# Performance work log

Hardware: AMD Instinct MI355X
Metric: run time of the kernel (lower is better)

Reference implementation:

```python
import math
import jax
import jax.numpy as jnp
from jax import lax

D_MODEL = 1024
BATCH = 2
SEQ = 8192
DEPTH = 4

GRID_W = 64
CTX_LEN = 256
D_MIX = D_MODEL
W_GROUP = D_MIX // 4
EPS = 1e-6
CONV_W = 3
ROPE_BASE = 10000.0

ML_HEADS = 4
ML_DH = W_GROUP // ML_HEADS
ML_CHUNK = 64

MLA_HEADS = 4
MLA_NOPE = 64
MLA_ROPE = 32
MLA_V = W_GROUP // MLA_HEADS
MLA_Q_LORA = 256
MLA_KV_LORA = 128
ATTN_BLOCK = 128

SSD_HEADDIM = 64
SSD_HEADS = W_GROUP // SSD_HEADDIM
SSD_GROUPS = 2
SSD_STATE = 128
SSD_CHUNK = 64

S5_GROUP = 16
S5_NGROUPS = W_GROUP // S5_GROUP
S5_STATE = 64

D_FF = 2816

ML_COLS = 4 * W_GROUP + 4 * ML_HEADS
MLA_COLS = MLA_Q_LORA + MLA_KV_LORA + MLA_ROPE
SSD_COLS = 2 * W_GROUP + 2 * SSD_GROUPS * SSD_STATE + 2 * SSD_HEADS
S5_COLS = W_GROUP
P_IN = ML_COLS + MLA_COLS + SSD_COLS + S5_COLS
SPLIT_IN = (ML_COLS, ML_COLS + MLA_COLS, ML_COLS + MLA_COLS + SSD_COLS)


def rmsnorm(x, g):
    x32 = x.astype(jnp.float32)
    y = x32 * lax.rsqrt(jnp.mean(x32 * x32, axis=-1, keepdims=True) + EPS)
    return (y * g.astype(jnp.float32)).astype(x.dtype)


def modulate(h, shift, scale):
    return h * (1 + scale) + shift


def dwconv(x, w, b=None):
    pad = (CONV_W - 1) // 2
    y = lax.conv_general_dilated(x, w[:, None, :].astype(x.dtype), window_strides=(1,),
                                 padding=((pad, pad),), dimension_numbers=('NWC', 'WIO', 'NWC'),
                                 feature_group_count=x.shape[-1])
    return y if b is None else y + b


def axial_rope_tables(n_tokens, dim):
    rows = n_tokens // GRID_W
    row = jnp.broadcast_to(jnp.arange(rows)[:, None], (rows, GRID_W)).reshape(-1).astype(jnp.float32)
    col = jnp.broadcast_to(jnp.arange(GRID_W)[None, :], (rows, GRID_W)).reshape(-1).astype(jnp.float32)
    n_freq = dim // 4
    inv = ROPE_BASE ** (-jnp.arange(n_freq, dtype=jnp.float32) / n_freq)
    ang = jnp.concatenate([row[:, None] * inv, col[:, None] * inv], axis=-1)
    return jnp.cos(ang), jnp.sin(ang)


def apply_rope(x, cos, sin):
    x1, x2 = jnp.split(x.astype(jnp.float32), 2, axis=-1)
    cs, sn = cos[:, None, :], sin[:, None, :]
    return jnp.concatenate([x1 * cs - x2 * sn, x1 * sn + x2 * cs], axis=-1).astype(x.dtype)


def mlstm_chunked(q, k, v, ig, lf, state):
    bsz, nh, T, dh = q.shape
    nc = T // ML_CHUNK

    def to_chunks(a):
        return jnp.moveaxis(a.reshape(a.shape[:2] + (nc, ML_CHUNK) + a.shape[3:]), 2, 0)

    mask = jnp.tril(jnp.ones((ML_CHUNK, ML_CHUNK), dtype=bool))

    def step(carry, blk):
        C, n, m = carry
        qb, kb, vb, ib, fb = blk
        b = jnp.cumsum(fb, axis=-1)
        dmat = jnp.where(mask, b[..., :, None] - b[..., None, :] + ib[..., None, :], -jnp.inf)
        inter = b + m[..., None]
        m_t = jnp.maximum(inter, jnp.max(dmat, axis=-1))
        w_inter = jnp.exp(inter - m_t)
        s = jnp.einsum('bhtd,bhsd->bhts', qb, kb) * jnp.exp(dmat - m_t[..., None])
        num = jnp.einsum('bhts,bhse->bhte', s, vb) + w_inter[..., None] * jnp.einsum('bhtd,bhde->bhte', qb, C)
        den = jnp.sum(s, axis=-1) + w_inter * jnp.einsum('bhtd,bhd->bht', qb, n)
        h = num / jnp.maximum(jnp.abs(den), jnp.exp(-m_t))[..., None]
        b_last = b[..., -1]
        w_log = b_last[..., None] - b + ib
        m_new = jnp.maximum(b_last + m, jnp.max(w_log, axis=-1))
        decay = jnp.exp(b_last + m - m_new)
        w_s = jnp.exp(w_log - m_new[..., None])
        C = decay[..., None, None] * C + jnp.einsum('bhs,bhsd,bhse->bhde', w_s, kb, vb)
        n = decay[..., None] * n + jnp.einsum('bhs,bhsd->bhd', w_s, kb)
        return (C, n, m_new), h

    state, h = lax.scan(step, state, tuple(to_chunks(a) for a in (q, k, v, ig, lf)))
    return jnp.moveaxis(h, 0, 2).reshape(bsz, nh, T, dh), state


def mlstm_mixer(pc, pl, gate_bias, norm_g):
    def prep(p):
        q, k, v, o, g = jnp.split(p, [W_GROUP, 2 * W_GROUP, 3 * W_GROUP, 4 * W_GROUP], axis=-1)
        bsz, T = p.shape[:2]

        def heads(a):
            return jnp.moveaxis(a.astype(jnp.float32).reshape(bsz, T, ML_HEADS, ML_DH), 2, 1)

        g = jnp.moveaxis(g.astype(jnp.float32).reshape(bsz, T, 4, ML_HEADS) + gate_bias, 1, 3)
        return heads(q), heads(k) * ML_DH ** -0.5, heads(v), o, g

    qc, kc, vc, oc, gc = prep(pc)
    ql, kl, vl, ol, gl = prep(pl)
    bsz = pl.shape[0]
    zero = (jnp.zeros((bsz, ML_HEADS, ML_DH, ML_DH), jnp.float32),
            jnp.zeros((bsz, ML_HEADS, ML_DH), jnp.float32),
            jnp.zeros((bsz, ML_HEADS), jnp.float32))
    flip = lambda a: jnp.flip(a, axis=2)
    hc_sum, hl_sum = 0.0, 0.0
    for d in range(2):
        ctx_args = (qc, kc, vc, gc[:, 2 * d], jax.nn.log_sigmoid(gc[:, 2 * d + 1]))
        lat_args = (ql, kl, vl, gl[:, 2 * d], jax.nn.log_sigmoid(gl[:, 2 * d + 1]))
        if d == 1:
            ctx_args = tuple(flip(a) for a in ctx_args)
            lat_args = tuple(flip(a) for a in lat_args)
        hc, st = mlstm_chunked(*ctx_args, zero)
        hl, _ = mlstm_chunked(*lat_args, st)
        if d == 1:
            hc, hl = flip(hc), flip(hl)
        hc_sum = hc_sum + hc
        hl_sum = hl_sum + hl

    def out(h, o):
        bsz_, _, T, _ = h.shape
        h = rmsnorm(jnp.moveaxis(h, 1, 2), norm_g.reshape(ML_HEADS, ML_DH)).reshape(bsz_, T, W_GROUP)
        return (h * jax.nn.sigmoid(o.astype(jnp.float32))).astype(o.dtype)

    return out(hc_sum, oc), out(hl_sum, ol)


def mla_mixer(pc, pl, q_norm, kv_norm, w_uq, w_ukv, cos, sin):
    scale = (MLA_NOPE + MLA_ROPE) ** -0.5

    def project(p, rotate):
        cq, ckv, kr = jnp.split(p, [MLA_Q_LORA, MLA_Q_LORA + MLA_KV_LORA], axis=-1)
        bsz, T = p.shape[:2]
        q = (rmsnorm(cq, q_norm) @ w_uq).reshape(bsz, T, MLA_HEADS, MLA_NOPE + MLA_ROPE)
        kv = (rmsnorm(ckv, kv_norm) @ w_ukv).reshape(bsz, T, MLA_HEADS, MLA_NOPE + MLA_V)
        q_nope, q_rope = jnp.split(q, [MLA_NOPE], axis=-1)
        k_nope, v = jnp.split(kv, [MLA_NOPE], axis=-1)
        kr = kr[:, :, None, :]
        if rotate:
            q_rope = apply_rope(q_rope, cos, sin)
            kr = apply_rope(kr, cos, sin)
        q = jnp.concatenate([q_nope, q_rope], axis=-1)
        k = jnp.concatenate([k_nope, jnp.broadcast_to(kr, k_nope.shape[:-1] + (MLA_ROPE,))], axis=-1)
        return q, k, v

    def attend(q, k, v):
        s = jnp.einsum('bqhd,bkhd->bhqk', q, k).astype(jnp.float32) * scale
        p = jax.nn.softmax(s, axis=-1).astype(v.dtype)
        return jnp.einsum('bhqk,bkhd->bqhd', p, v)

    qc, kc, vc = project(pc, False)
    ql, kl, vl = project(pl, True)
    bsz, Tc = pc.shape[:2]
    T = pl.shape[1]
    yc = attend(qc, kc, vc).reshape(bsz, Tc, W_GROUP)
    k_all = jnp.concatenate([kl, kc], axis=1)
    v_all = jnp.concatenate([vl, vc], axis=1)
    nb = T // ATTN_BLOCK
    qb = jnp.moveaxis(ql.reshape(bsz, nb, ATTN_BLOCK, MLA_HEADS, MLA_NOPE + MLA_ROPE), 1, 0)
    yl = lax.map(lambda qq: attend(qq, k_all, v_all), qb)
    yl = jnp.moveaxis(yl, 0, 1).reshape(bsz, T, W_GROUP)
    return yc, yl


def ssd_chunked(q, k, v, la, S):
    bsz, nh, T, _ = q.shape
    nc = T // SSD_CHUNK

    def to_chunks(a):
        return jnp.moveaxis(a.reshape(a.shape[:2] + (nc, SSD_CHUNK) + a.shape[3:]), 2, 0)

    mask = jnp.tril(jnp.ones((SSD_CHUNK, SSD_CHUNK), dtype=bool))

    def step(S, blk):
        qb, kb, vb, lb = blk
        cs = jnp.cumsum(lb, axis=-1)
        decay = jnp.exp(jnp.where(mask, cs[..., :, None] - cs[..., None, :], -jnp.inf))
        y = jnp.einsum('bhts,bhsp->bhtp', jnp.einsum('bhtn,bhsn->bhts', qb, kb) * decay, vb) \
            + jnp.exp(cs)[..., None] * jnp.einsum('bhtn,bhnp->bhtp', qb, S)
        w_s = jnp.exp(cs[..., -1:] - cs)
        S = jnp.exp(cs[..., -1])[..., None, None] * S + jnp.einsum('bhs,bhsn,bhsp->bhnp', w_s, kb, vb)
        return S, y

    S, y = lax.scan(step, S, tuple(to_chunks(a) for a in (q, k, v, la)))
    return jnp.moveaxis(y, 0, 2).reshape(bsz, nh, T, v.shape[-1]), S


def ssd_mixer(pc, pl, conv_w, conv_b, a_log, dt_bias, d_skip, norm_g):
    gn = SSD_GROUPS * SSD_STATE
    rep = SSD_HEADS // SSD_GROUPS

    def prep(p):
        z, xbc, dt = jnp.split(p, [W_GROUP, 2 * W_GROUP + 2 * gn], axis=-1)
        xbc = jax.nn.silu(dwconv(xbc, conv_w, conv_b)).astype(jnp.float32)
        xs, bm, cm = jnp.split(xbc, [W_GROUP, W_GROUP + gn], axis=-1)
        bsz, T = p.shape[:2]
        xs = jnp.moveaxis(xs.reshape(bsz, T, SSD_HEADS, SSD_HEADDIM), 2, 1)
        bm = jnp.repeat(jnp.moveaxis(bm.reshape(bsz, T, SSD_GROUPS, SSD_STATE), 2, 1), rep, axis=1)
        cm = jnp.repeat(jnp.moveaxis(cm.reshape(bsz, T, SSD_GROUPS, SSD_STATE), 2, 1), rep, axis=1)
        dt = jax.nn.softplus(dt.astype(jnp.float32).reshape(bsz, T, 2, SSD_HEADS) + dt_bias)
        return z, xs, bm, cm, jnp.moveaxis(dt, 1, 3)

    zc, xc, bc, cc, dtc = prep(pc)
    zl, xl, bl, cl, dtl = prep(pl)
    bsz = pl.shape[0]
    zero = jnp.zeros((bsz, SSD_HEADS, SSD_STATE, SSD_HEADDIM), jnp.float32)
    flip = lambda a: jnp.flip(a, axis=2)
    yc = d_skip[:, None, None] * xc
    yl = d_skip[:, None, None] * xl
    for d in range(2):
        A = -jnp.exp(a_log[d])[:, None]
        ctx_args = (cc, bc * dtc[:, d, ..., None], xc, dtc[:, d] * A)
        lat_args = (cl, bl * dtl[:, d, ..., None], xl, dtl[:, d] * A)
        if d == 1:
            ctx_args = tuple(flip(a) for a in ctx_args)
            lat_args = tuple(flip(a) for a in lat_args)
        hc, S = ssd_chunked(*ctx_args, zero)
        hl, _ = ssd_chunked(*lat_args, S)
        if d == 1:
            hc, hl = flip(hc), flip(hl)
        yc = yc + hc
        yl = yl + hl

    def out(y, z):
        bsz_, _, T, _ = y.shape
        y = jnp.moveaxis(y, 1, 2).reshape(bsz_, T, W_GROUP)
        return rmsnorm(y * jax.nn.silu(z.astype(jnp.float32)), norm_g).astype(z.dtype)

# ... rest of the reference not shown
```

## Files before the change

kernel.hip:

```cpp
#include <hip/hip_runtime.h>
#include <hip/hip_cooperative_groups.h>
#include <cstdio>
#include <cstdint>
namespace cg = cooperative_groups;

#ifndef PROBE_MASK
#define PROBE_MASK 63
#endif
#ifndef ZERO_FILL
#define ZERO_FILL 0
#endif
#ifndef MULTI_LAUNCH
#define MULTI_LAUNCH 0
#endif

typedef unsigned short bf16_t;
typedef short bf16x8 __attribute__((ext_vector_type(8)));
typedef float f32x4 __attribute__((ext_vector_type(4)));
typedef unsigned u32x4 __attribute__((ext_vector_type(4)));
typedef unsigned u32x2 __attribute__((ext_vector_type(2)));
#define DI __device__ __forceinline__
#define MFMA16(a, b, c) __builtin_amdgcn_mfma_f32_16x16x32_bf16((a), (b), (c), 0, 0, 0)

constexpr int NB = 2, T = 8192, TC = 256, NL = 4;
// ... 9 lines not shown
                 SZ_WGLU = (size_t)NL * 256 * 256 * 2, SZ_WOUT = (size_t)NL * 1024 * 1024 * 2, SZ_WUP = (size_t)NL * 5632 * 1024 * 2,
                 SZ_WDN = (size_t)NL * 1024 * 2816 * 2, SZ_MOD = (size_t)NL * 3 * 6144 * 4, SZ_CTX = (size_t)512 * 1024 * 4,
                 SZ_HY = (size_t)NROW * 1024 * 2, SZ_GML = (size_t)NROW * 16 * 4, SZ_DTR = (size_t)NROW * 8 * 4, SZ_SSQ = (size_t)NROW * 4 * 4,
                 SZ_QRAW = (size_t)NROW * 384 * 2, SZ_KH = (size_t)NB * 4 * TALL * 64 * 2 + (size_t)NB * TALL * 32 * 2, SZ_VT = (size_t)NB * 4 * 64 * TALL * 2,
                 SZ_S5S = (size_t)NB * 16 * 2 * NCH * 128 * 4, SZ_MLM = (size_t)16 * NCH * 32 * 4, SZ_SSA = (size_t)16 * NCH * 32 * 4,
                 SZ_P = (size_t)NROW * PINP * 2, SZ_MLS = (size_t)16 * NCH * 4160 * 4, SZ_SSDS = (size_t)16 * NCH * 8192 * 4;
constexpr size_t OFF_WIN = 0, OFF_WUQ = OFF_WIN + SZ_WIN, OFF_WUKV = OFF_WUQ + SZ_WUQ, OFF_WGLU = OFF_WUKV + SZ_WUKV,
                 OFF_WOUT = OFF_WGLU + SZ_WGLU, OFF_WUP = OFF_WOUT + SZ_WOUT, OFF_WDN = OFF_WUP + SZ_WUP, OFF_MOD = OFF_WDN + SZ_WDN,
                 OFF_CTX = OFF_MOD + SZ_MOD, OFF_HY = OFF_CTX + SZ_CTX, OFF_GML = OFF_HY + SZ_HY, OFF_DTR = OFF_GML + SZ_GML,
                 OFF_SSQ = OFF_DTR + SZ_DTR, OFF_QRAW = OFF_SSQ + SZ_SSQ, OFF_KH = OFF_QRAW + SZ_QRAW, OFF_VT = OFF_KH + SZ_KH,
                 OFF_S5S = OFF_VT + SZ_VT, OFF_MLM = OFF_S5S + SZ_S5S, OFF_SSA = OFF_MLM + SZ_MLM,
                 OFF_R = ((OFF_SSA + SZ_SSA + 255) / 256) * 256, OFF_P = OFF_R, OFF_MLS = OFF_P + SZ_P, OFF_SSDS = OFF_MLS + SZ_MLS,
                 WS_NEED = OFF_SSDS + SZ_SSDS;
static_assert((size_t)NROW * 5632 * 2 <= SZ_P + SZ_MLS + SZ_SSDS, "UG overlay");

constexpr size_t OFF_KR = OFF_KH + (size_t)NB * 4 * TALL * 64 * 2;
constexpr size_t OFF_YG = ((WS_NEED + 255) / 256) * 256;
constexpr size_t OFF_BAR = OFF_YG + (size_t)NROW * 256 * 2;
struct Params {
  const float *x, *c, *ctx, *c_ctx, *w_mod, *b_mod, *norm1, *norm2, *w_in, *ml_gate_bias, *ml_norm, *mla_q_norm, *mla_kv_norm,
      *mla_w_uq, *mla_w_ukv, *ssd_conv_w, *ssd_conv_b, *ssd_a_log, *ssd_dt_bias, *ssd_d, *ssd_norm, *s5_a_re, *s5_a_im, *s5_log_dt,
      *s5_b_re, *s5_b_im, *s5_c_re, *s5_c_im, *s5_d, *s5_w_glu, *w_out, *ffn_w_up, *ffn_conv_w, *ffn_w_down, *final_norm;
  float* xb;
  char* ws;
  int ph_lo, ph_hi;
};

typedef __bf16 hbf16x2 __attribute__((ext_vector_type(2)));
typedef float f32x2 __attribute__((ext_vector_type(2)));
DI bf16_t f2bf(float x) { return __builtin_bit_cast(bf16_t, (__bf16)x); }
DI float bf2f(bf16_t v) { return __uint_as_float(((unsigned)v) << 16); }
DI unsigned pack2(float lo, float hi) { f32x2 v = {lo, hi}; return __builtin_bit_cast(unsigned, __builtin_convertvector(v, hbf16x2)); }
DI float bflo(unsigned w) { return __uint_as_float(w << 16); }
DI float bfhi(unsigned w) { return __uint_as_float(w & 0xffff0000u); }
DI float silu_f(float x) { return x / (1.f + __expf(-x)); }
DI float sigm_f(float x) { return 1.f / (1.f + __expf(-x)); }
DI float softplus_f(float x) { return fmaxf(x, 0.f) + log1pf(__expf(-fabsf(x))); }
DI float logsigm_f(float x) { return fminf(x, 0.f) - log1pf(__expf(-fabsf(x))); }
DI float gelu_tanh_f(float x) { float u = 0.7978845608f * (x + 0.044715f * x * x * x); return x * sigm_f(2.f * u); }
DI float wave_sum(float v) { for (int o = 32; o; o >>= 1) v += __shfl_xor(v, o); return v; }
DI float wave_max(float v) { for (int o = 32; o; o >>= 1) v = fmaxf(v, __shfl_xor(v, o)); return v; }
DI float wave_incl_scan(float v, int lane) { for (int o = 1; o < 64; o <<= 1) { float t = __shfl_up(v, o); if (lane >= o) v += t; } return v; }
DI float red16_max(float v) { v = fmaxf(v, __shfl_xor(v, 1)); v = fmaxf(v, __shfl_xor(v, 2)); v = fmaxf(v, __shfl_xor(v, 4)); v = fmaxf(v, __shfl_xor(v, 8)); return v; }
DI float red16_sum(float v) { v += __shfl_xor(v, 1); v += __shfl_xor(v, 2); v += __shfl_xor(v, 4); v += __shfl_xor(v, 8); return v; }
DI bf16x8 ld_frag(const bf16_t* p) { return *(const bf16x8*)p; }
DI bf16x8 mk_frag(unsigned a, unsigned b, unsigned c, unsigned d) { u32x4 u = {a, b, c, d}; return __builtin_bit_cast(bf16x8, u); }
DI bf16x8 frag_from_f32(const float* p, float sgn) {
  float4 a = *(const float4*)p, b = *(const float4*)(p + 4);
  return mk_frag(pack2(a.x * sgn, a.y * sgn), pack2(a.z * sgn, a.w * sgn), pack2(b.x * sgn, b.y * sgn), pack2(b.z * sgn, b.w * sgn));
}
DI int ltid() { int t = threadIdx.x; asm volatile("" : "+v"(t)); return t; }
DI int row_of(int b, int part, int t) { return part ? NLAT + b * TC + t : b * T + t; }

DI void tr_tile(const float* __restrict__ src, int K, int N, bf16_t* __restrict__ dst, const float* gain, int glo, int ghi, int tk, int tn, float* tile) {
  const int tid = ltid(), c4 = tid & 15, rq = tid >> 4;
  const bool vec = (N & 3) == 0;
#pragma unroll
  for (int rr = 0; rr < 4; ++rr) {
    const int r = rr * 16 + rq, k = tk * 64 + r, n = tn * 64 + c4 * 4;
    float4 v;
    if (vec && n + 3 < N) v = *(const float4*)(src + (size_t)k * N + n);
    else { v.x = n < N ? src[(size_t)k * N + n] : 0.f; v.y = n + 1 < N ? src[(size_t)k * N + n + 1] : 0.f; v.z = n + 2 < N ? src[(size_t)k * N + n + 2] : 0.f; v.w = n + 3 < N ? src[(size_t)k * N + n + 3] : 0.f; }
    if (gain && k >= glo && k < ghi) { const float g = gain[k - glo]; v.x *= g; v.y *= g; v.z *= g; v.w *= g; }
    *(float4*)(tile + r * 68 + c4 * 4) = v;
  }
  __syncthreads();
#pragma unroll
  for (int q = 0; q < 2; ++q) {
    const int id = tid + 256 * q, n = id >> 3, k0 = (id & 7) * 8;
    u32x4 o;
    o.x = pack2(tile[(k0 + 0) * 68 + n], tile[(k0 + 1) * 68 + n]); o.y = pack2(tile[(k0 + 2) * 68 + n], tile[(k0 + 3) * 68 + n]);
    o.z = pack2(tile[(k0 + 4) * 68 + n], tile[(k0 + 5) * 68 + n]); o.w = pack2(tile[(k0 + 6) * 68 + n], tile[(k0 + 7) * 68 + n]);
    *(u32x4*)(dst + (size_t)(tn * 64 + n) * K + tk * 64 + k0) = o;
  }
  __syncthreads();
}

constexpr int TR_PER_LAYER = 3128, P0_TR = NL * TR_PER_LAYER, P0_MOD = NL * 96, P0_CPX = NLAT * 1024 / 4096, P0_CPC = 512 * 1024 / 4096;
constexpr int P0_ZERO = (int)((WS_NEED - OFF_HY + 65535) / 65536);
constexpr int P0_ITEMS = P0_TR + P0_MOD + P0_CPX + P0_CPC + (ZERO_FILL ? P0_ZERO : 0);

DI void p0_item(const Params& p, int item, char* smem) {
  const int tid = ltid();
  if (item < P0_MOD) {
    const int l = item / 96, cb = item % 96, cl = tid & 63, kq = tid >> 6;
    float* sv = (float*)smem;
    float* red = sv + 3072;
    for (int i = tid; i < 1024; i += 256) { sv[i] = silu_f(p.c[i]); sv[1024 + i] = silu_f(p.c[1024 + i]); sv[2048 + i] = silu_f(p.c_ctx[i]); }
    __syncthreads();
    const int col = cb * 64 + cl; const float* W = p.w_mod + (size_t)l * 1024 * 6144 + col;
    float a0 = 0.f, a1 = 0.f, a2 = 0.f;
#pragma unroll 16
    for (int k = kq * 256; k < kq * 256 + 256; ++k) { const float w = W[(size_t)k * 6144]; a0 += sv[k] * w; a1 += sv[1024 + k] * w; a2 += sv[2048 + k] * w; }
    red[(kq * 3 + 0) * 64 + cl] = a0; red[(kq * 3 + 1) * 64 + cl] = a1; red[(kq * 3 + 2) * 64 + cl] = a2;
    __syncthreads();
    if (tid < 192) {
      const int s = tid >> 6; const float bm = p.b_mod[l * 6144 + col];
      const float v = red[(0 * 3 + s) * 64 + cl] + red[(1 * 3 + s) * 64 + cl] + red[(2 * 3 + s) * 64 + cl] + red[(3 * 3 + s) * 64 + cl] + bm;
      ((float*)(p.ws + OFF_MOD))[(size_t)(l * 3 + s) * 6144 + col] = v;
    }
    __syncthreads();
    return;
  }
  item -= P0_MOD;
  if (item < P0_TR) {
    const int l = item / TR_PER_LAYER; int t = item % TR_PER_LAYER; float* tile = (float*)smem;
    if (t < 704) { tr_tile(p.w_in + (size_t)l * 1024 * 2744, 1024, 2744, (bf16_t*)(p.ws + OFF_WIN) + (size_t)l * 2816 * 1024, nullptr, 0, 0, t / 44, t % 44, tile); return; }
    t -= 704;
    if (t < 24) { tr_tile(p.mla_w_uq + (size_t)l * 256 * 384, 256, 384, (bf16_t*)(p.ws + OFF_WUQ) + (size_t)l * 384 * 256, p.mla_q_norm + l * 256, 0, 256, t / 6, t % 6, tile); return; }
    t -= 24;
    if (t < 16) { tr_tile(p.mla_w_ukv + (size_t)l * 128 * 512, 128, 512, (bf16_t*)(p.ws + OFF_WUKV) + (size_t)l * 512 * 128, p.mla_kv_norm + l * 128, 0, 128, t / 8, t % 8, tile); return; }
    t -= 16;
    if (t < 16) { tr_tile(p.s5_w_glu + (size_t)l * 256 * 256, 256, 256, (bf16_t*)(p.ws + OFF_WGLU) + (size_t)l * 256 * 256, nullptr, 0, 0, t / 4, t % 4, tile); return; }
    t -= 16;
    if (t < 256) { tr_tile(p.w_out + (size_t)l * 1024 * 1024, 1024, 1024, (bf16_t*)(p.ws + OFF_WOUT) + (size_t)l * 1024 * 1024, p.ssd_norm + l * 256, 512, 768, t / 16, t % 16, tile); return; }
    t -= 256;
    if (t < 1408) { tr_tile(p.ffn_w_up + (size_t)l * 1024 * 5632, 1024, 5632, (bf16_t*)(p.ws + OFF_WUP) + (size_t)l * 5632 * 1024, nullptr, 0, 0, t / 88, t % 88, tile); return; }
    t -= 1408;
    tr_tile(p.ffn_w_down + (size_t)l * 2816 * 1024, 2816, 1024, (bf16_t*)(p.ws + OFF_WDN) + (size_t)l * 1024 * 2816, nullptr, 0, 0, t / 16, t % 16, tile);
    return;
  }
  item -= P0_TR;
  if (item >= P0_CPX + P0_CPC) {
    item -= P0_CPX + P0_CPC;
    char* z = p.ws + OFF_HY + (size_t)item * 65536;
    const size_t lim = WS_NEED - OFF_HY - (size_t)item * 65536;
    for (int i = 0; i < 16; ++i) { const size_t o = (size_t)(i * 256 + tid) * 16; if (o < lim) *(u32x4*)(z + o) = (u32x4){0u, 0u, 0u, 0u}; }
    return;
  }
  const float* src; float* dst;
  if (item < P0_CPX) { src = p.x + (size_t)item * 4096; dst = p.xb + (size_t)item * 4096; }
  else { item -= P0_CPX; src = p.ctx + (size_t)item * 4096; dst = (float*)(p.ws + OFF_CTX) + (size_t)item * 4096; }
  for (int i = 0; i < 4; ++i) { const int o = (i * 256 + tid) * 4; *(float4*)(dst + o) = *(const float4*)(src + o); }
}

DI void norm_item(const Params& p, int l, int which, int item) {
  const int lane = ltid() & 63, w = __builtin_amdgcn_readfirstlane(ltid() >> 6), row = item * 4 + w;
  const float* x = row < NLAT ? p.xb + (size_t)row * 1024 : (const float*)(p.ws + OFF_CTX) + (size_t)(row - NLAT) * 1024;
  float4 v[4]; float ss = 0.f;
#pragma unroll
  for (int i = 0; i < 4; ++i) { v[i] = *(const float4*)(x + (i * 64 + lane) * 4); ss += v[i].x * v[i].x + v[i].y * v[i].y + v[i].z * v[i].z + v[i].w * v[i].w; }
  ss = wave_sum(ss);
  const float rstd = rsqrtf(ss * (1.f / 1024.f) + 1e-6f);
  const int s = row < NLAT ? row / T : 2;
  const float* g = (which ? p.norm2 : p.norm1) + l * 1024;
  const float* md = (const float*)(p.ws + OFF_MOD) + (size_t)(l * 3 + s) * 6144 + (which ? 3072 : 0);
  bf16_t* H = (bf16_t*)(p.ws + OFF_HY) + (size_t)row * 1024;
#pragma unroll
  for (int i = 0; i < 4; ++i) {
    const int k = (i * 64 + lane) * 4;
    const float4 g4 = *(const float4*)(g + k), sh = *(const float4*)(md + k), sc = *(const float4*)(md + 1024 + k);
    u32x2 o; o.x = pack2(v[i].x * rstd * g4.x * (1.f + sc.x) + sh.x, v[i].y * rstd * g4.y * (1.f + sc.y) + sh.y);
    o.y = pack2(v[i].z * rstd * g4.z * (1.f + sc.z) + sh.z, v[i].w * rstd * g4.w * (1.f + sc.w) + sh.w);
    *(u32x2*)(H + k) = o;
  }
}

DI u32x4 scale_bf8(u32x4 q, float s) {
  q.x = pack2(bflo(q.x) * s, bfhi(q.x) * s); q.y = pack2(bflo(q.y) * s, bfhi(q.y) * s);
  q.z = pack2(bflo(q.z) * s, bfhi(q.z) * s); q.w = pack2(bflo(q.w) * s, bfhi(q.w) * s); return q;
}
#define GEMM_STEP(AR, BR, KT)                                                                                         \
  {                                                                                                                   \
    if (AMODE == 1 && (KT) >= 8 && (KT) < 12) {                                                                       \
      _Pragma("unroll") for (int i = 0; i < 4; ++i) AR[i] = scale_bf8(AR[i], rs[i]);                                  \
    }                                                                                                                 \
    _Pragma("unroll") for (int i = 0; i < 4; ++i) { *(u32x4*)(As + (r0 + 32 * i) * 72 + cc * 8) = AR[i]; *(u32x4*)(Bs + (r0 + 32 * i) * 72 + cc * 8) = BR[i]; } \
    __syncthreads();                                                                                                  \
    if ((KT) + 2 < nk) {                                                                                              \
      _Pragma("unroll") for (int i = 0; i < 4; ++i) { AR[i] = *(const u32x4*)(ap + i * astep + ((KT) + 2) * 64); BR[i] = *(const u32x4*)(bp + i * bstep + ((KT) + 2) * 64); } \
    }                                                                                                                 \
    __builtin_amdgcn_sched_barrier(0);                                                                                \
    _Pragma("unroll") for (int ks = 0; ks < 2; ++ks) {                                                                \
      bf16x8 af[4], bfr[4];                                                                                           \
      _Pragma("unroll") for (int i = 0; i < 4; ++i) { af[i] = ld_frag(As + (64 * wm + 16 * i + l15) * 72 + ks * 32 + g4 * 8); bfr[i] = ld_frag(Bs + (64 * wn + 16 * i + l15) * 72 + ks * 32 + g4 * 8); } \
      _Pragma("unroll") for (int i = 0; i < 4; ++i)                                                                   \
        _Pragma("unroll") for (int j = 0; j < 4; ++j) acc[i][j] = MFMA16(bfr[j], af[i], acc[i][j]);                   \
    }                                                                                                                 \
    __syncthreads();                                                                                                  \
  }
template <int AMODE, int STAGE, class Epi>
DI void gemm_tile(const bf16_t* __restrict__ A, int lda, const bf16_t* __restrict__ Bt, int ldb, int K, int m0, int n0, char* smem, const float* ssq, Epi epi) {
  bf16_t* As = (bf16_t*)smem; bf16_t* Bs = As + 128 * 72;
  const int tid = ltid(), lane = tid & 63, w = __builtin_amdgcn_readfirstlane(tid >> 6), wm = w >> 1, wn = w & 1, l15 = lane & 15, g4 = lane >> 4;
  u32x4 ar0[4], br0[4], ar1[4], br1[4]; float rs[4];
  const int r0 = tid >> 3, cc = tid & 7;
  const bf16_t* ap = A + (size_t)(m0 + r0) * lda + cc * 8;
  const bf16_t* bp = Bt + (size_t)(n0 + r0) * ldb + cc * 8;
  const size_t astep = (size_t)32 * lda, bstep = (size_t)32 * ldb;
  if (AMODE == 1) {
#pragma unroll
    for (int i = 0; i < 4; ++i) { const float* q = ssq + (m0 + r0 + 32 * i); rs[i] = rsqrtf((q[0] + q[NROW] + q[2 * NROW] + q[3 * NROW]) * (1.f / 256.f) + 1e-6f); }
  }
  f32x4 acc[4][4];
#pragma unroll
  for (int i = 0; i < 4; ++i)
#pragma unroll
    for (int j = 0; j < 4; ++j) acc[i][j] = (f32x4){0.f, 0.f, 0.f, 0.f};
  const int nk = K >> 6;
#pragma unroll
  for (int i = 0; i < 4; ++i) { ar0[i] = *(const u32x4*)(ap + i * astep); br0[i] = *(const u32x4*)(bp + i * bstep); }
#pragma unroll
  for (int i = 0; i < 4; ++i) { ar1[i] = *(const u32x4*)(ap + i * astep + 64); br1[i] = *(const u32x4*)(bp + i * bstep + 64); }
  for (int kt = 0; kt < nk; kt += 2) {
    GEMM_STEP(ar0, br0, kt)
    GEMM_STEP(ar1, br1, kt + 1)
  }
  if (STAGE == 2) {
    float* Tf = (float*)smem;
#pragma unroll
    for (int h = 0; h < 2; ++h) {
      if (wm == h) {
#pragma unroll
        for (int i = 0; i < 4; ++i)
#pragma unroll
          for (int j = 0; j < 4; ++j) *(f32x4*)(Tf + (16 * i + l15) * 132 + 64 * wn + 16 * j + 4 * g4) = acc[i][j];
      }
      __syncthreads();
#pragma unroll
      for (int q = 0; q < 8; ++q) { const int id = tid + 256 * q, r = id >> 5, c = id & 31; epi(m0 + 64 * h + r, n0 + c * 4, *(const f32x4*)(Tf + r * 132 + c * 4)); }
      __syncthreads();
    }
    return;
  }
#pragma unroll
  for (int i = 0; i < 4; ++i)
#pragma unroll
    for (int j = 0; j < 4; ++j) epi(m0 + 64 * wm + 16 * i + l15, n0 + 64 * wn + 16 * j + 4 * g4, acc[i][j]);
}

DI void store_bf4(bf16_t* dst, f32x4 v) { u32x2 o; o.x = pack2(v[0], v[1]); o.y = pack2(v[2], v[3]); *(u32x2*)dst = o; }

DI void gemm_in_item(const Params& p, int l, int item, char* smem) {
  const int mt = item / 22, nt = item % 22;
  bf16_t* P = (bf16_t*)(p.ws + OFF_P); float* GML = (float*)(p.ws + OFF_GML); float* DTR = (float*)(p.ws + OFF_DTR);
  bf16_t* Ts = (bf16_t*)smem;
  const int m0 = mt * 128, n0 = nt * 128;
  gemm_tile<0, 0>((const bf16_t*)(p.ws + OFF_HY), 1024, (const bf16_t*)(p.ws + OFF_WIN) + (size_t)l * 2816 * 1024, 1024, 1024, mt * 128, nt * 128, smem, nullptr,
               [&](int row, int col, f32x4 v) {
                 store_bf4(Ts + (row - m0) * 136 + (col - n0), v);
                 if (col >= 1024 && col < 1040) *(f32x4*)(GML + (size_t)row * 16 + (col - 1024)) = v;
                 if (col >= 2480 && col < 2488) *(f32x4*)(DTR + (size_t)row * 8 + (col - 2480)) = v;
               });
  __syncthreads();
  { const int tid = ltid();
#pragma unroll
    for (int i = 0; i < 8; ++i) { const int id = tid + 256 * i, r = id >> 4, c = id & 15; *(u32x4*)(P + (size_t)(m0 + r) * PINP + n0 + c * 8) = *(const u32x4*)(Ts + r * 136 + c * 8); } }
  __syncthreads();
}

DI void tile_rstd(const bf16_t* P, int m0, int col0, int ncols, float* rst) {
  const int tid = ltid(), r = tid >> 1, hf = tid & 1, n = ncols >> 1;
  const bf16_t* src = P + (size_t)(m0 + r) * PINP + col0 + hf * n;
  float ss = 0.f;
  for (int c = 0; c < n; c += 8) { const u32x4 q = *(const u32x4*)(src + c);
    ss += bflo(q.x) * bflo(q.x) + bfhi(q.x) * bfhi(q.x) + bflo(q.y) * bflo(q.y) + bfhi(q.y) * bfhi(q.y) + bflo(q.z) * bflo(q.z) + bfhi(q.z) * bfhi(q.z) + bflo(q.w) * bflo(q.w) + bfhi(q.w) * bfhi(q.w); }
// ... 635 lines not shown
        cf[ks] = frag_from_f32(src, k < 64 ? 1.f : -1.f);
      }
#pragma unroll
      for (int blk = 0; blk < 4; ++blk) {
        asm volatile("s_waitcnt lgkmcnt(0)" ::: "memory");
#pragma unroll 4
        for (int st = 0; st < 16; ++st) {
          const int step = blk * 16 + st, s = dir ? 63 - step : step;
          s5_step(q, us, s, xr, xi);
          xs[(s & 15) * 136 + lane] = f2bf(xr); xs[(s & 15) * 136 + 64 + lane] = f2bf(xi);
        }
        asm volatile("s_waitcnt lgkmcnt(0)" ::: "memory");
        f32x4 a = {0.f, 0.f, 0.f, 0.f};
#pragma unroll
        for (int ks = 0; ks < 4; ++ks) a = MFMA16(ld_frag(xs + l15 * 136 + ks * 32 + g4 * 8), cf[ks], a);
        const int ib = dir ? 3 - blk : blk;
        yt[ib] += a;
      }
    }
#pragma unroll
    for (int ib = 0; ib < 4; ++ib)
#pragma unroll
      for (int j = 0; j < 4; ++j) {
        const int tok = 16 * ib + 4 * g4 + j, ch = g * 16 + l15;
        const float u = bf2f(P[(size_t)(row0 + tok) * PINP + C_S5 + ch]);
        YG[(size_t)(row0 + tok) * 256 + ch] = f2bf(gelu_tanh_f(yt[ib][j] + p.s5_d[l * 256 + ch] * u));
      }
  }
  __syncthreads();
}
DI void glu_item(const Params& p, int l, int item, char* smem) {
  const int mt = item >> 1, nt = item & 1;
  const bf16_t* YG = (const bf16_t*)(p.ws + OFF_YG); bf16_t* Y = (bf16_t*)(p.ws + OFF_HY);
  gemm_tile<0, 0>(YG, 256, (const bf16_t*)(p.ws + OFF_WGLU) + (size_t)l * 256 * 256, 256, 256, mt * 128, nt * 128, smem, nullptr,
                  [&](int row, int col, f32x4 v) {
                    const u32x2 yv = *(const u32x2*)(YG + (size_t)row * 256 + col);
                    f32x4 o; o[0] = bflo(yv.x) * sigm_f(v[0]); o[1] = bfhi(yv.x) * sigm_f(v[1]); o[2] = bflo(yv.y) * sigm_f(v[2]); o[3] = bfhi(yv.y) * sigm_f(v[3]);
                    store_bf4(Y + (size_t)row * 1024 + 768 + col, o);
                  });
}

DI void outproj_item(const Params& p, int l, int item, char* smem) {
  const int mt = item >> 3, nt = item & 7;
  const float* MOD = (const float*)(p.ws + OFF_MOD);
  gemm_tile<1, 2>((const bf16_t*)(p.ws + OFF_HY), 1024, (const bf16_t*)(p.ws + OFF_WOUT) + (size_t)l * 1024 * 1024, 1024, 1024, mt * 128, nt * 128, smem, (const float*)(p.ws + OFF_SSQ),
               [&](int row, int col, f32x4 v) {
                 const int s = row < NLAT ? row / T : 2;
                 const f32x4 gt = *(const f32x4*)(MOD + (size_t)(l * 3 + s) * 6144 + 2048 + col);
                 float* xp = row < NLAT ? p.xb + (size_t)row * 1024 + col : (float*)(p.ws + OFF_CTX) + (size_t)(row - NLAT) * 1024 + col;
                 *(f32x4*)xp = *(f32x4*)xp + gt * v;
               });
}
DI void ffnup_item(const Params& p, int l, int item, char* smem) {
  const int mt = item / 44, nt = item % 44;
  bf16_t* UG = (bf16_t*)(p.ws + OFF_R);
  bf16_t* Ts = (bf16_t*)smem;
  const int m0 = mt * 128, n0 = nt * 128;
  gemm_tile<0, 0>((const bf16_t*)(p.ws + OFF_HY), 1024, (const bf16_t*)(p.ws + OFF_WUP) + (size_t)l * 5632 * 1024, 1024, 1024, mt * 128, nt * 128, smem, nullptr,
               [&](int row, int col, f32x4 v) { store_bf4(Ts + (row - m0) * 136 + (col - n0), v); });
  __syncthreads();
  { const int tid = ltid();
#pragma unroll
    for (int i = 0; i < 8; ++i) { const int id = tid + 256 * i, r = id >> 4, c = id & 15; *(u32x4*)(UG + (size_t)(m0 + r) * 5632 + n0 + c * 8) = *(const u32x4*)(Ts + r * 136 + c * 8); } }
  __syncthreads();
}
DI void act_item(const Params& p, int l, int item) {
  bf16_t* UG = (bf16_t*)(p.ws + OFF_R);
  const float* cw = p.ffn_conv_w + (size_t)l * 3 * DFF;
  for (int i = 0; i < 11; ++i) {
    const int id = ltid() + 256 * i, r = id / 352, cc = id % 352, row = item * 8 + r, k = cc * 8;
    int t, tl; if (row < NLAT) { t = row % T; tl = T; } else { t = (row - NLAT) % TC; tl = TC; }
    bf16_t* up = UG + (size_t)row * 5632 + k; const bf16_t* gp = up + DFF;
    const u32x4 z = {0u, 0u, 0u, 0u};
    const u32x4 u = *(const u32x4*)up, g0 = *(const u32x4*)gp, gm = t > 0 ? *(const u32x4*)(gp - 5632) : z, gn = t < tl - 1 ? *(const u32x4*)(gp + 5632) : z;
    const float uf[8] = {bflo(u.x), bfhi(u.x), bflo(u.y), bfhi(u.y), bflo(u.z), bfhi(u.z), bflo(u.w), bfhi(u.w)};
    const float a[8] = {bflo(gm.x), bfhi(gm.x), bflo(gm.y), bfhi(gm.y), bflo(gm.z), bfhi(gm.z), bflo(gm.w), bfhi(gm.w)};
    const float m[8] = {bflo(g0.x), bfhi(g0.x), bflo(g0.y), bfhi(g0.y), bflo(g0.z), bfhi(g0.z), bflo(g0.w), bfhi(g0.w)};
    const float n[8] = {bflo(gn.x), bfhi(gn.x), bflo(gn.y), bfhi(gn.y), bflo(gn.z), bfhi(gn.z), bflo(gn.w), bfhi(gn.w)};
    float o[8];
#pragma unroll
    for (int j = 0; j < 8; ++j) o[j] = silu_f(cw[k + j] * a[j] + cw[DFF + k + j] * m[j] + cw[2 * DFF + k + j] * n[j]) * uf[j];
    u32x4 ov; ov.x = pack2(o[0], o[1]); ov.y = pack2(o[2], o[3]); ov.z = pack2(o[4], o[5]); ov.w = pack2(o[6], o[7]);
    *(u32x4*)up = ov;
  }
}
DI void ffndown_item(const Params& p, int l, int item, char* smem) {
  const int mt = item >> 3, nt = item & 7;
  const float* MOD = (const float*)(p.ws + OFF_MOD);
  gemm_tile<0, 2>((const bf16_t*)(p.ws + OFF_R), 5632, (const bf16_t*)(p.ws + OFF_WDN) + (size_t)l * 1024 * 2816, 2816, 2816, mt * 128, nt * 128, smem, nullptr,
               [&](int row, int col, f32x4 v) {
                 const int s = row < NLAT ? row / T : 2;
                 const f32x4 gt = *(const f32x4*)(MOD + (size_t)(l * 3 + s) * 6144 + 5120 + col);
                 float* xp = row < NLAT ? p.xb + (size_t)row * 1024 + col : (float*)(p.ws + OFF_CTX) + (size_t)(row - NLAT) * 1024 + col;
                 *(f32x4*)xp = *(f32x4*)xp + gt * v;
               });
}
DI void final_item(const Params& p, int item) {
  const int lane = ltid() & 63, w = __builtin_amdgcn_readfirstlane(ltid() >> 6), row = item * 4 + w;
  float* x = p.xb + (size_t)row * 1024;
  float4 v[4]; float ss = 0.f;
#pragma unroll
  for (int i = 0; i < 4; ++i) { v[i] = *(const float4*)(x + (i * 64 + lane) * 4); ss += v[i].x * v[i].x + v[i].y * v[i].y + v[i].z * v[i].z + v[i].w * v[i].w; }
  ss = wave_sum(ss);
  const float rstd = rsqrtf(ss * (1.f / 1024.f) + 1e-6f);
#pragma unroll
  for (int i = 0; i < 4; ++i) {
    const int k = (i * 64 + lane) * 4; const float4 g = *(const float4*)(p.final_norm + k);
    float4 o; o.x = v[i].x * rstd * g.x; o.y = v[i].y * rstd * g.y; o.z = v[i].z * rstd * g.z; o.w = v[i].w * rstd * g.w;
    *(float4*)(x + k) = o;
  }
}

constexpr int PPL = 11;
constexpr int N_PHASES = 2 + NL * PPL;
#define FOR_ITEMS(n) for (int it = blockIdx.x; it < (n); it += gridDim.x)

DI void run_phase(const Params& p, int ph, char* smem) {
  if (ph == 0) { FOR_ITEMS(P0_ITEMS) p0_item(p, it, smem); return; }
  if (ph == N_PHASES - 1) { FOR_ITEMS(NLAT / 4) final_item(p, it); return; }
  const int l = (ph - 1) / PPL, k = (ph - 1) % PPL;
  const int mtiles = (l == NL - 1) ? 128 : 132;
  switch (k) {
    case 0: FOR_ITEMS(NROW / 4) norm_item(p, l, 0, it); break;
    case 1: FOR_ITEMS(132 * 22) gemm_in_item(p, l, it, smem); break;
    case 2: FOR_ITEMS(2112) s5_p1(p, l, it, smem); break;
    case 3: {
      constexpr int n0 = 2112, n1 = n0 + 2112, n2 = n1 + 528, n3 = n2 + 396, n5 = n3 + 66;
      FOR_ITEMS(n5 + 16) {
        if (it < n0) ssd_p1(p, l, it, smem);
        else if (it < n1) mlstm_p1(p, l, it - n0, smem);
        else if (it < n2) kvproj_item(p, l, it - n1, smem);
        else if (it < n3) qproj_item(p, l, it - n2, smem);
        else if (it < n5) ropek_item(p, it - n3);
        else s5_p2(p, l, it - n5);
      }
    } break;
    case 4: {
      constexpr int n0 = 528, n1 = n0 + 512, n2 = n1 + 260;
      FOR_ITEMS(n2) { if (it < n0) s5_p3(p, l, it, smem); else if (it < n1) ssd_p2(p, it - n0); else mlstm_p2(p, it - n1); }
    } break;
    case 5: {
      constexpr int n0 = 528, n2 = n0 + 1056, n3x = n2 + 1056, n3 = n3x + 264;
      const bool late = blockIdx.x >= (gridDim.x >> 1);
      if (!late) { FOR_ITEMS(n0) attn_item(p, it, smem); }
      FOR_ITEMS(n3) {
        if (it < n0) continue;
        if (it < n2) ssd_p3(p, l, it - n0, smem);
        else if (it < n3x) mlstm_p3(p, l, it - n2, smem);
        else glu_item(p, l, it - n3x, smem);
      }
      if (late) { FOR_ITEMS(n0) attn_item(p, it, smem); }
    } break;
    case 6: FOR_ITEMS(mtiles * 8) outproj_item(p, l, it, smem); break;
    case 7: FOR_ITEMS(mtiles * 32) norm_item(p, l, 1, it); break;
    case 8: FOR_ITEMS(mtiles * 44) ffnup_item(p, l, it, smem); break;
    case 9: FOR_ITEMS(mtiles * 16) act_item(p, l, it); break;
    case 10: FOR_ITEMS(mtiles * 8) ffndown_item(p, l, it, smem); break;
  }
}

#ifndef HASH_LO
#define HASH_LO OFF_MOD
#define HASH_HI WS_NEED
#endif
#ifndef PROBE_N
#define PROBE_N 0
#endif
DI void hash_dump(const Params& p) {
  const size_t NOUT = (size_t)NLAT * 1024, nw = (HASH_HI - HASH_LO) / 4;
  const unsigned* wsw = (const unsigned*)(p.ws + HASH_LO);
  for (size_t i = (size_t)blockIdx.x * 256 + threadIdx.x; i < NOUT; i += (size_t)gridDim.x * 256) {
    unsigned h = 12345u;
    for (size_t j = i; j < nw; j += NOUT) h = h * 1664525u + wsw[j];
    p.xb[i] = (float)(h & 0xFFFFFFu);
  }
}

#define XB_TMO      128
#define XB_XCNT(j)  (256  + 64 * (j))
#define XB_XSUB(j)  (1280 + 64 * (j))
#define XB_XGEN(j)  (2304 + 64 * (j))
#define XB_TOP      3328
#define XB_TOPGEN   3392
#define XCD_BAR_WORDS 3456
#define XB_SPIN_CAP (1u << 22)
#define LAS __attribute__((address_space(3)))
DI unsigned xb_ld(unsigned* p) { return __hip_atomic_load(p, __ATOMIC_RELAXED, __HIP_MEMORY_SCOPE_AGENT); }
DI unsigned xb_add(unsigned* p, unsigned v) { return __hip_atomic_fetch_add(p, v, __ATOMIC_RELAXED, __HIP_MEMORY_SCOPE_AGENT); }
DI unsigned xb_xcc_id() { return (unsigned)__builtin_amdgcn_s_getreg((3 << 11) | 20) & 0xFu; }
#define XB_SPIN(cond, bar) do { unsigned _sp = 0; while (cond) { __builtin_amdgcn_s_sleep(1); \
    if ((++_sp & 255u) == 0u) { if (xb_ld(&(bar)[XB_TMO])) break; if (_sp > XB_SPIN_CAP) { atomicAdd(&(bar)[XB_TMO], 1u); break; } } } } while (0)
struct XcdBarrier { unsigned* bar; unsigned x; volatile LAS unsigned* st; };
DI XcdBarrier xcd_barrier_post(unsigned* bar, volatile LAS unsigned* st) {
  XcdBarrier b; b.bar = bar; b.x = xb_xcc_id(); b.st = st;
  if (threadIdx.x == 0) (void)xb_add(&bar[XB_XCNT(b.x)], 1u);
  return b;
}
DI void xcd_barrier_complete(unsigned* bar, unsigned x, unsigned& nloc, unsigned& nx) {
  const unsigned G = gridDim.x;
  unsigned sum, cnt, mine, sp = 0u;
  for (;;) {
    sum = 0u; cnt = 0u; mine = 0u;
#pragma unroll
    for (unsigned j = 0; j < 16; ++j) { const unsigned c = xb_ld(&bar[XB_XCNT(j)]); sum += c; cnt += (c > 0u) ? 1u : 0u; mine = (j == x) ? c : mine; }
    if (sum == G) break;
    __builtin_amdgcn_s_sleep(1);
    if ((++sp & 255u) == 0u) { if (xb_ld(&bar[XB_TMO])) break; if (sp > XB_SPIN_CAP) { atomicAdd(&bar[XB_TMO], 1u); break; } }
  }
  nloc = mine > 0u ? mine : 1u; nx = cnt > 0u ? cnt : 1u;
}
// ... 75 lines not shown
```

Measured before the change: 7.020 ms.

## Fuse FFN depthwise conv and SiLU gating into the up-projection GEMM epilogue

Interleaves the up/gate weight rows so each 128-column output tile holds 64 up and 64 matching gate channels. Each tile covers 126 sequence rows plus a one-row halo on each side, with clamped A-row loads at sequence edges. The conv+SiLU gate is computed from shared memory and only the activated 2816-wide result is written. This removes the separate activation phase, its grid sync, and the round trip of the 5632-wide intermediate through global memory. The cost is extra GEMM tiles from overlapping halo rows (138 m-tiles instead of 132) and recomputation of halo rows.

```diff
diff --git a/kernel.hip b/kernel.hip
--- a/kernel.hip
+++ b/kernel.hip
@@ -85,7 +85,7 @@
 DI int ltid() { int t = threadIdx.x; asm volatile("" : "+v"(t)); return t; }
 DI int row_of(int b, int part, int t) { return part ? NLAT + b * TC + t : b * T + t; }
 
-DI void tr_tile(const float* __restrict__ src, int K, int N, bf16_t* __restrict__ dst, const float* gain, int glo, int ghi, int tk, int tn, float* tile) {
+DI void tr_tile(const float* __restrict__ src, int K, int N, bf16_t* __restrict__ dst, const float* gain, int glo, int ghi, int tk, int tn, float* tile, int drow0 = -1) {
   const int tid = ltid(), c4 = tid & 15, rq = tid >> 4;
   const bool vec = (N & 3) == 0;
 #pragma unroll
@@ -104,7 +104,7 @@
     u32x4 o;
     o.x = pack2(tile[(k0 + 0) * 68 + n], tile[(k0 + 1) * 68 + n]); o.y = pack2(tile[(k0 + 2) * 68 + n], tile[(k0 + 3) * 68 + n]);
     o.z = pack2(tile[(k0 + 4) * 68 + n], tile[(k0 + 5) * 68 + n]); o.w = pack2(tile[(k0 + 6) * 68 + n], tile[(k0 + 7) * 68 + n]);
-    *(u32x4*)(dst + (size_t)(tn * 64 + n) * K + tk * 64 + k0) = o;
+    *(u32x4*)(dst + (size_t)((drow0 >= 0 ? drow0 : tn * 64) + n) * K + tk * 64 + k0) = o;
   }
   __syncthreads();
 }
@@ -148,7 +148,7 @@
     t -= 16;
     if (t < 256) { tr_tile(p.w_out + (size_t)l * 1024 * 1024, 1024, 1024, (bf16_t*)(p.ws + OFF_WOUT) + (size_t)l * 1024 * 1024, p.ssd_norm + l * 256, 512, 768, t / 16, t % 16, tile); return; }
     t -= 256;
-    if (t < 1408) { tr_tile(p.ffn_w_up + (size_t)l * 1024 * 5632, 1024, 5632, (bf16_t*)(p.ws + OFF_WUP) + (size_t)l * 5632 * 1024, nullptr, 0, 0, t / 88, t % 88, tile); return; }
+    if (t < 1408) { tr_tile(p.ffn_w_up + (size_t)l * 1024 * 5632, 1024, 5632, (bf16_t*)(p.ws + OFF_WUP) + (size_t)l * 5632 * 1024, nullptr, 0, 0, t / 88, t % 88, tile, (t % 88) < 44 ? (t % 88) * 128 : ((t % 88) - 44) * 128 + 64); return; }
     t -= 1408;
     tr_tile(p.ffn_w_down + (size_t)l * 2816 * 1024, 2816, 1024, (bf16_t*)(p.ws + OFF_WDN) + (size_t)l * 1024 * 2816, nullptr, 0, 0, t / 16, t % 16, tile);
     return;
@@ -201,7 +201,7 @@
     _Pragma("unroll") for (int i = 0; i < 4; ++i) { *(u32x4*)(As + (r0 + 32 * i) * 72 + cc * 8) = AR[i]; *(u32x4*)(Bs + (r0 + 32 * i) * 72 + cc * 8) = BR[i]; } \
     __syncthreads();                                                                                                  \
     if ((KT) + 2 < nk) {                                                                                              \
-      _Pragma("unroll") for (int i = 0; i < 4; ++i) { AR[i] = *(const u32x4*)(ap + i * astep + ((KT) + 2) * 64); BR[i] = *(const u32x4*)(bp + i * bstep + ((KT) + 2) * 64); } \
+      _Pragma("unroll") for (int i = 0; i < 4; ++i) { AR[i] = *(const u32x4*)((CLAMP ? apx[i] : ap + i * astep) + ((KT) + 2) * 64); BR[i] = *(const u32x4*)(bp + i * bstep + ((KT) + 2) * 64); } \
     }                                                                                                                 \
     __builtin_amdgcn_sched_barrier(0);                                                                                \
     _Pragma("unroll") for (int ks = 0; ks < 2; ++ks) {                                                                \
@@ -212,8 +212,8 @@
     }                                                                                                                 \
     __syncthreads();                                                                                                  \
   }
-template <int AMODE, int STAGE, class Epi>
-DI void gemm_tile(const bf16_t* __restrict__ A, int lda, const bf16_t* __restrict__ Bt, int ldb, int K, int m0, int n0, char* smem, const float* ssq, Epi epi) {
+template <int AMODE, int STAGE, class Epi, int CLAMP = 0>
+DI void gemm_tile(const bf16_t* __restrict__ A, int lda, const bf16_t* __restrict__ Bt, int ldb, int K, int m0, int n0, char* smem, const float* ssq, Epi epi, int rlo = 0, int rhi = 0) {
   bf16_t* As = (bf16_t*)smem; bf16_t* Bs = As + 128 * 72;
   const int tid = ltid(), lane = tid & 63, w = __builtin_amdgcn_readfirstlane(tid >> 6), wm = w >> 1, wn = w & 1, l15 = lane & 15, g4 = lane >> 4;
   u32x4 ar0[4], br0[4], ar1[4], br1[4]; float rs[4];
@@ -221,6 +221,11 @@
   const bf16_t* ap = A + (size_t)(m0 + r0) * lda + cc * 8;
   const bf16_t* bp = Bt + (size_t)(n0 + r0) * ldb + cc * 8;
   const size_t astep = (size_t)32 * lda, bstep = (size_t)32 * ldb;
+  const bf16_t* apx[4];
+  if (CLAMP) {
+#pragma unroll
+    for (int i = 0; i < 4; ++i) { int r = m0 + r0 + 32 * i; r = r < rlo ? rlo : (r > rhi ? rhi : r); apx[i] = A + (size_t)r * lda + cc * 8; }
+  }
   if (AMODE == 1) {
 #pragma unroll
     for (int i = 0; i < 4; ++i) { const float* q = ssq + (m0 + r0 + 32 * i); rs[i] = rsqrtf((q[0] + q[NROW] + q[2 * NROW] + q[3 * NROW]) * (1.f / 256.f) + 1e-6f); }
@@ -232,9 +237,9 @@
     for (int j = 0; j < 4; ++j) acc[i][j] = (f32x4){0.f, 0.f, 0.f, 0.f};
   const int nk = K >> 6;
 #pragma unroll
-  for (int i = 0; i < 4; ++i) { ar0[i] = *(const u32x4*)(ap + i * astep); br0[i] = *(const u32x4*)(bp + i * bstep); }
-#pragma unroll
-  for (int i = 0; i < 4; ++i) { ar1[i] = *(const u32x4*)(ap + i * astep + 64); br1[i] = *(const u32x4*)(bp + i * bstep + 64); }
+  for (int i = 0; i < 4; ++i) { ar0[i] = *(const u32x4*)(CLAMP ? apx[i] : ap + i * astep); br0[i] = *(const u32x4*)(bp + i * bstep); }
+#pragma unroll
+  for (int i = 0; i < 4; ++i) { ar1[i] = *(const u32x4*)((CLAMP ? apx[i] : ap + i * astep) + 64); br1[i] = *(const u32x4*)(bp + i * bstep + 64); }
   for (int kt = 0; kt < nk; kt += 2) {
     GEMM_STEP(ar0, br0, kt)
     GEMM_STEP(ar1, br1, kt + 1)
@@ -976,42 +981,46 @@
                });
 }
 DI void ffnup_item(const Params& p, int l, int item, char* smem) {
-  const int mt = item / 44, nt = item % 44;
-  bf16_t* UG = (bf16_t*)(p.ws + OFF_R);
+  const int mtile = item / 44, nt = item % 44;
+  int seq0, slen, ti;
+  if (mtile < 132) { seq0 = (mtile / 66) * T; slen = T; ti = mtile % 66; }
+  else { const int j = mtile - 132; seq0 = NLAT + (j / 3) * TC; slen = TC; ti = j % 3; }
+  const int m0 = seq0 + 126 * ti - 1, n0 = nt * 128;
+  bf16_t* ACT = (bf16_t*)(p.ws + OFF_R);
   bf16_t* Ts = (bf16_t*)smem;
-  const int m0 = mt * 128, n0 = nt * 128;
-  gemm_tile<0, 0>((const bf16_t*)(p.ws + OFF_HY), 1024, (const bf16_t*)(p.ws + OFF_WUP) + (size_t)l * 5632 * 1024, 1024, 1024, mt * 128, nt * 128, smem, nullptr,
-               [&](int row, int col, f32x4 v) { store_bf4(Ts + (row - m0) * 136 + (col - n0), v); });
-  __syncthreads();
-  { const int tid = ltid();
-#pragma unroll
-    for (int i = 0; i < 8; ++i) { const int id = tid + 256 * i, r = id >> 4, c = id & 15; *(u32x4*)(UG + (size_t)(m0 + r) * 5632 + n0 + c * 8) = *(const u32x4*)(Ts + r * 136 + c * 8); } }
-  __syncthreads();
-}
-DI void act_item(const Params& p, int l, int item) {
-  bf16_t* UG = (bf16_t*)(p.ws + OFF_R);
-  const float* cw = p.ffn_conv_w + (size_t)l * 3 * DFF;
-  for (int i = 0; i < 11; ++i) {
-    const int id = ltid() + 256 * i, r = id / 352, cc = id % 352, row = item * 8 + r, k = cc * 8;
-    int t, tl; if (row < NLAT) { t = row % T; tl = T; } else { t = (row - NLAT) % TC; tl = TC; }
-    bf16_t* up = UG + (size_t)row * 5632 + k; const bf16_t* gp = up + DFF;
-    const u32x4 z = {0u, 0u, 0u, 0u};
-    const u32x4 u = *(const u32x4*)up, g0 = *(const u32x4*)gp, gm = t > 0 ? *(const u32x4*)(gp - 5632) : z, gn = t < tl - 1 ? *(const u32x4*)(gp + 5632) : z;
-    const float uf[8] = {bflo(u.x), bfhi(u.x), bflo(u.y), bfhi(u.y), bflo(u.z), bfhi(u.z), bflo(u.w), bfhi(u.w)};
-    const float a[8] = {bflo(gm.x), bfhi(gm.x), bflo(gm.y), bfhi(gm.y), bflo(gm.z), bfhi(gm.z), bflo(gm.w), bfhi(gm.w)};
-    const float m[8] = {bflo(g0.x), bfhi(g0.x), bflo(g0.y), bfhi(g0.y), bflo(g0.z), bfhi(g0.z), bflo(g0.w), bfhi(g0.w)};
-    const float n[8] = {bflo(gn.x), bfhi(gn.x), bflo(gn.y), bfhi(gn.y), bflo(gn.z), bfhi(gn.z), bflo(gn.w), bfhi(gn.w)};
-    float o[8];
-#pragma unroll
-    for (int j = 0; j < 8; ++j) o[j] = silu_f(cw[k + j] * a[j] + cw[DFF + k + j] * m[j] + cw[2 * DFF + k + j] * n[j]) * uf[j];
-    u32x4 ov; ov.x = pack2(o[0], o[1]); ov.y = pack2(o[2], o[3]); ov.z = pack2(o[4], o[5]); ov.w = pack2(o[6], o[7]);
-    *(u32x4*)up = ov;
-  }
+  auto epi = [&](int row, int col, f32x4 v) {
+    const int lr = row - m0, c = col - n0, t = 126 * ti - 1 + lr;
+    if (c >= 64 && (t < 0 || t >= slen)) v = (f32x4){0.f, 0.f, 0.f, 0.f};
+    store_bf4(Ts + lr * 136 + c, v);
+  };
+  gemm_tile<0, 0, decltype(epi), 1>((const bf16_t*)(p.ws + OFF_HY), 1024, (const bf16_t*)(p.ws + OFF_WUP) + (size_t)l * 5632 * 1024, 1024, 1024, m0, n0, smem, nullptr, epi, seq0, seq0 + slen - 1);
+  __syncthreads();
+  {
+    const int tid = ltid();
+    const float* cw = p.ffn_conv_w + (size_t)l * 3 * DFF + nt * 64;
+#pragma unroll
+    for (int q = 0; q < 4; ++q) {
+      const int id = tid + 256 * q, lr = 1 + (id >> 3), c8 = (id & 7) * 8, t = 126 * ti - 1 + lr;
+      if (id < 1008 && t < slen) {
+        const u32x4 uu = *(const u32x4*)(Ts + lr * 136 + c8), gm = *(const u32x4*)(Ts + (lr - 1) * 136 + 64 + c8), g0 = *(const u32x4*)(Ts + lr * 136 + 64 + c8), gn = *(const u32x4*)(Ts + (lr + 1) * 136 + 64 + c8);
+        const float uf[8] = {bflo(uu.x), bfhi(uu.x), bflo(uu.y), bfhi(uu.y), bflo(uu.z), bfhi(uu.z), bflo(uu.w), bfhi(uu.w)};
+        const float a[8] = {bflo(gm.x), bfhi(gm.x), bflo(gm.y), bfhi(gm.y), bflo(gm.z), bfhi(gm.z), bflo(gm.w), bfhi(gm.w)};
+        const float m[8] = {bflo(g0.x), bfhi(g0.x), bflo(g0.y), bfhi(g0.y), bflo(g0.z), bfhi(g0.z), bflo(g0.w), bfhi(g0.w)};
+        const float n[8] = {bflo(gn.x), bfhi(gn.x), bflo(gn.y), bfhi(gn.y), bflo(gn.z), bfhi(gn.z), bflo(gn.w), bfhi(gn.w)};
+        float o[8];
+#pragma unroll
+        for (int j = 0; j < 8; ++j) o[j] = silu_f(cw[c8 + j] * a[j] + cw[DFF + c8 + j] * m[j] + cw[2 * DFF + c8 + j] * n[j]) * uf[j];
+        u32x4 ov; ov.x = pack2(o[0], o[1]); ov.y = pack2(o[2], o[3]); ov.z = pack2(o[4], o[5]); ov.w = pack2(o[6], o[7]);
+        *(u32x4*)(ACT + (size_t)(seq0 + t) * DFF + nt * 64 + c8) = ov;
+      }
+    }
+  }
+  __syncthreads();
 }
 DI void ffndown_item(const Params& p, int l, int item, char* smem) {
   const int mt = item >> 3, nt = item & 7;
   const float* MOD = (const float*)(p.ws + OFF_MOD);
-  gemm_tile<0, 2>((const bf16_t*)(p.ws + OFF_R), 5632, (const bf16_t*)(p.ws + OFF_WDN) + (size_t)l * 1024 * 2816, 2816, 2816, mt * 128, nt * 128, smem, nullptr,
+  gemm_tile<0, 2>((const bf16_t*)(p.ws + OFF_R), DFF, (const bf16_t*)(p.ws + OFF_WDN) + (size_t)l * 1024 * 2816, 2816, 2816, mt * 128, nt * 128, smem, nullptr,
                [&](int row, int col, f32x4 v) {
                  const int s = row < NLAT ? row / T : 2;
                  const f32x4 gt = *(const f32x4*)(MOD + (size_t)(l * 3 + s) * 6144 + 5120 + col);
@@ -1035,7 +1044,7 @@
   }
 }
 
-constexpr int PPL = 11;
+constexpr int PPL = 10;
 constexpr int N_PHASES = 2 + NL * PPL;
 #define FOR_ITEMS(n) for (int it = blockIdx.x; it < (n); it += gridDim.x)
 
@@ -1077,9 +1086,8 @@
     } break;
     case 6: FOR_ITEMS(mtiles * 8) outproj_item(p, l, it, smem); break;
     case 7: FOR_ITEMS(mtiles * 32) norm_item(p, l, 1, it); break;
-    case 8: FOR_ITEMS(mtiles * 44) ffnup_item(p, l, it, smem); break;
-    case 9: FOR_ITEMS(mtiles * 16) act_item(p, l, it); break;
-    case 10: FOR_ITEMS(mtiles * 8) ffndown_item(p, l, it, smem); break;
+    case 8: FOR_ITEMS(((l == NL - 1) ? 132 : 138) * 44) ffnup_item(p, l, it, smem); break;
+    case 9: FOR_ITEMS(mtiles * 8) ffndown_item(p, l, it, smem); break;
   }
 }
 
```

Result: faster. 6.780 ms (-3.4%).
